# Performance work log

Hardware: AMD Instinct MI355X
Metric: run time of the kernel (lower is better)

## Reference

```python
import math
import jax, jax.numpy as jnp
from jax import lax

D_MODEL = 2048
BATCH = 1
SEQ = 16384
DEPTH = 2

ATT_HEADS = 8
ATT_QK_DIM = 64
ATT_V_DIM = 2 * ATT_QK_DIM
ATT_WIDTH = ATT_HEADS * ATT_V_DIM
Q_BLOCK = 128
ROPE_THETA = 500000.0
ROT_DIM = ATT_QK_DIM // 4
POOL_WINDOWS = (2, 4, 8, 16)
N_POOL = len(POOL_WINDOWS)
POOL_CH = 128
POOL_WIDTH = N_POOL * POOL_CH
SSM_GROUP_CH = 16
SSM_WIDTH = 512
SSM_GROUPS = SSM_WIDTH // SSM_GROUP_CH
SSM_STATE = 64
D_FF = 4 * D_MODEL
N_BRANCH = 3
DEEPNORM_ALPHA = (2.0 * DEPTH) ** 0.25
DEEPNORM_BETA = (8.0 * DEPTH) ** -0.25
LN_EPS = 1e-5

Q_COLS = ATT_HEADS * 2 * ATT_QK_DIM
K_COLS = ATT_HEADS * 2 * ATT_QK_DIM
V_COLS = ATT_HEADS * ATT_V_DIM
GATE_COLS = N_BRANCH * D_MODEL
IN_COLS = Q_COLS + K_COLS + V_COLS + POOL_WIDTH + SSM_WIDTH + GATE_COLS
SPLITS = [Q_COLS, Q_COLS + K_COLS, Q_COLS + K_COLS + V_COLS,
          Q_COLS + K_COLS + V_COLS + POOL_WIDTH,
          Q_COLS + K_COLS + V_COLS + POOL_WIDTH + SSM_WIDTH]


def layer_norm(x, g, b):
    xf = x.astype(jnp.float32)
    mu = jnp.mean(xf, axis=-1, keepdims=True)
    var = jnp.mean(jnp.square(xf - mu), axis=-1, keepdims=True)
    return ((xf - mu) * lax.rsqrt(var + LN_EPS)).astype(x.dtype) * g + b


def rotary_tables(positions):
    inv_freq = ROPE_THETA ** (-jnp.arange(0, ROT_DIM, 2, dtype=jnp.float32) / ROT_DIM)
    ang = positions.astype(jnp.float32)[..., None] * inv_freq
    return jnp.cos(ang)[:, :, None, None, :], jnp.sin(ang)[:, :, None, None, :]


def apply_partial_rotary(t, cos, sin):
    half = ROT_DIM // 2
    tr = t[..., :ROT_DIM].astype(jnp.float32)
    t1, t2 = tr[..., :half], tr[..., half:]
    rot = jnp.concatenate([t1 * cos - t2 * sin, t2 * cos + t1 * sin], axis=-1).astype(t.dtype)
    return jnp.concatenate([rot, t[..., ROT_DIM:]], axis=-1)


def diff_attention(q, k, v, lam):
    bsz, s = q.shape[0], q.shape[1]
    nb = s // Q_BLOCK
    scale = 1.0 / math.sqrt(ATT_QK_DIM)
    k1, k2 = k[..., 0, :], k[..., 1, :]
    qb1 = jnp.moveaxis(q[..., 0, :].reshape(bsz, nb, Q_BLOCK, ATT_HEADS, ATT_QK_DIM), 1, 0)
    qb2 = jnp.moveaxis(q[..., 1, :].reshape(bsz, nb, Q_BLOCK, ATT_HEADS, ATT_QK_DIM), 1, 0)
    kpos = jnp.arange(s)
    neg = jnp.finfo(jnp.float32).min

    def block(args):
        i, a1, a2 = args
        qpos = i * Q_BLOCK + jnp.arange(Q_BLOCK)
        mask = (kpos[None, :] <= qpos[:, None])[None, None]
        s1 = jnp.einsum('bqhd,bkhd->bhqk', a1, k1).astype(jnp.float32) * scale
        s2 = jnp.einsum('bqhd,bkhd->bhqk', a2, k2).astype(jnp.float32) * scale
        p1 = jax.nn.softmax(jnp.where(mask, s1, neg), axis=-1)
        p2 = jax.nn.softmax(jnp.where(mask, s2, neg), axis=-1)
        attn = (p1 - lam * p2).astype(v.dtype)
        return jnp.einsum('bhqk,bkhd->bqhd', attn, v)

    out = lax.map(block, (jnp.arange(nb), qb1, qb2))
    return jnp.moveaxis(out, 0, 1).reshape(bsz, s, ATT_HEADS, ATT_V_DIM)


def multiscale_pool(u, w_pool, pool_scale):
    bsz, s, _ = u.shape
    uf = u.astype(jnp.float32).reshape(bsz, s, N_POOL, POOL_CH)
    cs0 = jnp.concatenate([jnp.zeros((bsz, 1, N_POOL, POOL_CH), jnp.float32),
                           jnp.cumsum(uf, axis=1)], axis=1)
    t = jnp.arange(s)
    outs = []
    for g, w in enumerate(POOL_WINDOWS):
        lo = jnp.pad(cs0[:, :, g], ((0, 0), (w - 1, 0), (0, 0)))[:, :s]
        cnt = jnp.minimum(t + 1, w).astype(jnp.float32)[None, :, None]
        outs.append((cs0[:, 1:, g] - lo) / cnt - uf[:, :, g])
    pooled = jnp.stack(outs, axis=2).astype(u.dtype)
    mixed = jnp.einsum('bsgc,gcd->bsgd', pooled, w_pool)
    return mixed.reshape(bsz, s, POOL_WIDTH) * pool_scale


def s5_ssm(u, a_re, a_im, log_dt, b_re, b_im, c_re, c_im, d_skip):
    f32 = jnp.float32
    bsz, s, _ = u.shape
    uf = u.astype(f32).reshape(bsz, s, SSM_GROUPS, SSM_GROUP_CH)
    ar, ai = a_re.astype(f32), a_im.astype(f32)
    dt = jnp.exp(log_dt.astype(f32))[:, None]
    mag = jnp.exp(ar * dt)
    ab_re, ab_im = mag * jnp.cos(ai * dt), mag * jnp.sin(ai * dt)
    den = ar * ar + ai * ai
    nr, ni = ab_re - 1.0, ab_im
    f_re = (nr * ar + ni * ai) / den
    f_im = (ni * ar - nr * ai) / den
    br, bi = b_re.astype(f32), b_im.astype(f32)
    bb_re = f_re[..., None] * br - f_im[..., None] * bi
    bb_im = f_re[..., None] * bi + f_im[..., None] * br
    bu_re = jnp.einsum('bsgh,gph->bsgp', uf, bb_re)
    bu_im = jnp.einsum('bsgh,gph->bsgp', uf, bb_im)
    a_re_t = jnp.broadcast_to(ab_re, bu_re.shape)
    a_im_t = jnp.broadcast_to(ab_im, bu_im.shape)

    def combine(e1, e2):
        a1r, a1i, b1r, b1i = e1
        a2r, a2i, b2r, b2i = e2
        return (a2r * a1r - a2i * a1i, a2r * a1i + a2i * a1r,
                a2r * b1r - a2i * b1i + b2r, a2r * b1i + a2i * b1r + b2i)

    _, _, xr, xi = lax.associative_scan(combine, (a_re_t, a_im_t, bu_re, bu_im), axis=1)
    y = (jnp.einsum('bsgp,ghp->bsgh', xr, c_re.astype(f32))
         - jnp.einsum('bsgp,ghp->bsgh', xi, c_im.astype(f32))
         + d_skip.astype(f32).reshape(SSM_GROUPS, SSM_GROUP_CH) * uf)
    return y.reshape(bsz, s, SSM_WIDTH).astype(u.dtype)


def setup_inputs(seed: int = 0) -> dict:
    key = jax.random.key(seed)
    ks = jax.random.split(key, 32)
    L = DEPTH

    def nrm(k, shape, scale):
        return jax.random.normal(k, shape, jnp.float32) * scale

    n_idx = jnp.arange(SSM_STATE, dtype=jnp.float32)
    return {
        "x": nrm(ks[0], (BATCH, SEQ, D_MODEL), 1.0),
        "positions": jnp.broadcast_to(jnp.arange(SEQ, dtype=jnp.int32)[None, :], (BATCH, SEQ)),
        "ln_in_g": 1.0 + nrm(ks[1], (D_MODEL,), 0.02),
        "ln_in_b": nrm(ks[2], (D_MODEL,), 0.02),
        "w_in": nrm(ks[3], (L, D_MODEL, IN_COLS), D_MODEL ** -0.5),
        "b_gate": nrm(ks[4], (L, GATE_COLS), 0.02),
        "lam_q1": nrm(ks[5], (L, ATT_QK_DIM), 0.1),
        "lam_k1": nrm(ks[6], (L, ATT_QK_DIM), 0.1),
        "lam_q2": nrm(ks[7], (L, ATT_QK_DIM), 0.1),
        "lam_k2": nrm(ks[8], (L, ATT_QK_DIM), 0.1),
        "subln_g": 1.0 + nrm(ks[9], (L, ATT_V_DIM), 0.02),
        "pool_w": nrm(ks[10], (L, N_POOL, POOL_CH, POOL_CH), POOL_CH ** -0.5),
        "pool_scale": 1.0 + nrm(ks[11], (L, POOL_WIDTH), 0.02),
        "ssm_a_re": -0.5 * jnp.exp(nrm(ks[12], (L, SSM_GROUPS, SSM_STATE), 0.01)),
        "ssm_a_im": math.pi * n_idx + nrm(ks[13], (L, SSM_GROUPS, SSM_STATE), 0.01),
        "ssm_log_dt": jax.random.uniform(ks[14], (L, SSM_GROUPS), jnp.float32,
                                         math.log(1e-3), math.log(1e-1)),
        "ssm_b_re": nrm(ks[15], (L, SSM_GROUPS, SSM_STATE, SSM_GROUP_CH), (2.0 * SSM_GROUP_CH) ** -0.5),
        "ssm_b_im": nrm(ks[16], (L, SSM_GROUPS, SSM_STATE, SSM_GROUP_CH), (2.0 * SSM_GROUP_CH) ** -0.5),
        "ssm_c_re": nrm(ks[17], (L, SSM_GROUPS, SSM_GROUP_CH, SSM_STATE), 0.5),
        "ssm_c_im": nrm(ks[18], (L, SSM_GROUPS, SSM_GROUP_CH, SSM_STATE), 0.5),
        "ssm_d": nrm(ks[19], (L, SSM_WIDTH), 1.0),
        "glu_w": nrm(ks[20], (L, SSM_WIDTH, SSM_WIDTH), SSM_WIDTH ** -0.5),
        "glu_b": nrm(ks[21], (L, SSM_WIDTH), 0.02),
        "proj_attn": nrm(ks[22], (L, ATT_WIDTH, D_MODEL), ATT_WIDTH ** -0.5),
        "proj_pool": nrm(ks[23], (L, POOL_WIDTH, D_MODEL), POOL_WIDTH ** -0.5),
        "proj_ssm": nrm(ks[24], (L, SSM_WIDTH, D_MODEL), SSM_WIDTH ** -0.5),
        "w_out": nrm(ks[25], (L, D_MODEL, D_MODEL), DEEPNORM_BETA * D_MODEL ** -0.5),
        "ln1_g": 1.0 + nrm(ks[26], (L, D_MODEL), 0.02),
        "ln1_b": nrm(ks[27], (L, D_MODEL), 0.02),
        "w_up": nrm(ks[28], (L, D_MODEL, D_FF), D_MODEL ** -0.5),
        "w_down": nrm(ks[29], (L, D_FF, D_MODEL), DEEPNORM_BETA * D_FF ** -0.5),
        "ln2_g": 1.0 + nrm(ks[30], (L, D_MODEL), 0.02),
        "ln2_b": nrm(ks[31], (L, D_MODEL), 0.02),
    }


def reference(x, positions, ln_in_g, ln_in_b, w_in, b_gate, lam_q1, lam_k1, lam_q2, lam_k2,
              subln_g, pool_w, pool_scale, ssm_a_re, ssm_a_im, ssm_log_dt, ssm_b_re, ssm_b_im,
              ssm_c_re, ssm_c_im, ssm_d, glu_w, glu_b, proj_attn, proj_pool, proj_ssm, w_out,
              ln1_g, ln1_b, w_up, w_down, ln2_g, ln2_b):
    bsz, s, _ = x.shape
    h = layer_norm(x, ln_in_g, ln_in_b)
    cos, sin = rotary_tables(positions)
    for l in range(DEPTH):
        lam_init = 0.8 - 0.6 * math.exp(-0.3 * l)
        proj = h @ w_in[l]
        q, k, v, u_pool, u_ssm, g = jnp.split(proj, SPLITS, axis=-1)
        gates = jax.nn.sigmoid(g + b_gate[l]).reshape(bsz, s, N_BRANCH, D_MODEL)

        q = apply_partial_rotary(q.reshape(bsz, s, ATT_HEADS, 2, ATT_QK_DIM), cos, sin)
        k = apply_partial_rotary(k.reshape(bsz, s, ATT_HEADS, 2, ATT_QK_DIM), cos, sin)
        v = v.reshape(bsz, s, ATT_HEADS, ATT_V_DIM)
        f32 = jnp.float32
        lam = (jnp.exp(jnp.sum(lam_q1[l].astype(f32) * lam_k1[l].astype(f32)))
               - jnp.exp(jnp.sum(lam_q2[l].astype(f32) * lam_k2[l].astype(f32))) + lam_init)
        o = diff_attention(q, k, v, lam)
        of = o.astype(f32)
        o = (of * lax.rsqrt(jnp.mean(of * of, axis=-1, keepdims=True) + LN_EPS)).astype(x.dtype)
        y_attn = (o * subln_g[l] * (1.0 - lam_init)).reshape(bsz, s, ATT_WIDTH)

        y_pool = multiscale_pool(u_pool, pool_w[l], pool_scale[l])

        y_s = jax.nn.gelu(s5_ssm(u_ssm, ssm_a_re[l], ssm_a_im[l], ssm_log_dt[l], ssm_b_re[l],
                                 ssm_b_im[l], ssm_c_re[l], ssm_c_im[l], ssm_d[l]))
        y_ssm = y_s * jax.nn.sigmoid(y_s @ glu_w[l] + glu_b[l])

        merged = (gates[:, :, 0] * (y_attn @ proj_attn[l])
                  + gates[:, :, 1] * (y_pool @ proj_pool[l])
                  + gates[:, :, 2] * (y_ssm @ proj_ssm[l]))
        h = layer_norm(DEEPNORM_ALPHA * h + merged @ w_out[l], ln1_g[l], ln1_b[l])

        ff = jnp.square(jax.nn.relu(h @ w_up[l])) @ w_down[l]
        h = layer_norm(DEEPNORM_ALPHA * h + ff, ln2_g[l], ln2_b[l])
    return h
```

## Files before the change

### kernel.hip

```cpp
#include <hip/hip_runtime.h>
#include <hip/hip_cooperative_groups.h>
#include <hip/hip_bf16.h>
#include <cstdio>
#include <cstdint>
#include <cmath>
namespace cg = cooperative_groups;
namespace pg8 {
#define PG8_LAS __attribute__((address_space(3)))
typedef unsigned short bf16_t;
typedef short bf16x8 __attribute__((ext_vector_type(8)));
typedef float f32x4 __attribute__((ext_vector_type(4)));
typedef unsigned u32x4 __attribute__((ext_vector_type(4)));
constexpr int BM = 256, BK = 64, HALF = 128, HTB = HALF * BK * 2  , STAGE_BYTES = 8 * HTB, NXCD = 8, WGM = 8;

__host__ __device__ __forceinline__ int lds_byte(int r, int c) { const int st = (r >> 4) * 2 + (c >> 5), rr = r & 15, cc = c & 31, ob = rr * 64 + cc * 2; return st * 1024 + (ob ^ (((ob >> 9) & 1) << 5)); }
__host__ __device__ __forceinline__ void stage_rc(int b, int& R, int& C) { const int st = b / 1024, sb = b % 1024, swz = sb ^ (((sb >> 9) & 1) << 5); R = (st >> 1) * 16 + swz / 64; C = (st & 1) * 32 + (swz % 64) / 2; }
__host__ __device__ __forceinline__ int perm32(int rho) { const int n = rho >> 4, i = rho & 15; return 8 * (i >> 2) + 4 * n + (i & 3); }

struct Unit { int pm, pn; };
struct Gemm { const bf16_t* A; const bf16_t* Bt; int M, N, K; };

struct StaticOrder {
    int nM, nN, nwg, G, c;
    __host__ __device__ void init(int M, int N, int G_, int c_) { nM = M / BM; nN = N / BM; nwg = nM * nN; G = G_; c = c_; }
// ... 246 lines not shown
                        u32x4e w; w.x = cvt_pk_bf16(v0[0], v0[1]); w.y = cvt_pk_bf16(v0[2], v0[3]); w.z = cvt_pk_bf16(v1[0], v1[1]); w.w = cvt_pk_bf16(v1[2], v1[3]);
                        *(u32x4e*)(rowp + bj * HALF) = w;
                    }
                }
        }
    }
};

template <int MODE> struct EpiGen {
    static constexpr bool PERM = true, AFTER_DRAIN = false;
    bf16_t* O; int ldc; const float* vec; const bf16_t* aux; int ldaux;
    __device__ __forceinline__ void operator()(const f32x4 (&acc)[2][2][4][2], const Unit& u, int wr, int wc, int fr, int fq) const {
        int row0 = u.pm * BM + wr * 64 + fr, col0 = u.pn * BM + wc * 32 + 8 * fq; asm volatile("" : "+v"(row0));
        f32x4 bv[2][2];
        if (MODE == 0 || MODE == 1) {
#pragma unroll
            for (int bj = 0; bj < 2; ++bj)
#pragma unroll
                for (int n = 0; n < 2; ++n) bv[bj][n] = *(const f32x4*)(vec + col0 + bj * HALF + 4 * n);
        }
#pragma unroll
        for (int ai = 0; ai < 2; ++ai)
#pragma unroll
            for (int m = 0; m < 4; ++m) {
                const int row = row0 + ai * HALF + m * 16;
                bf16_t* rowp = O + (size_t)row * ldc + col0;
#pragma unroll
                for (int bj = 0; bj < 2; ++bj) {
                    f32x4 v0 = acc[ai][bj][m][0], v1 = acc[ai][bj][m][1];
                    if (MODE == 0) { v0 = v0 * bv[bj][0]; v1 = v1 * bv[bj][1]; }
                    if (MODE == 1 || MODE == 2) {
                        const u32x4e a = *(const u32x4e*)(aux + (size_t)row * ldaux + col0 + bj * HALF);
                        const f32x4 a0 = {bf_lo(a.x), bf_hi(a.x), bf_lo(a.y), bf_hi(a.y)}, a1 = {bf_lo(a.z), bf_hi(a.z), bf_lo(a.w), bf_hi(a.w)};
                        if (MODE == 1) {
                            v0 = v0 + bv[bj][0]; v1 = v1 + bv[bj][1];
#pragma unroll
                            for (int j = 0; j < 4; ++j) { v0[j] = sigmoidf_(v0[j]); v1[j] = sigmoidf_(v1[j]); }
                        }
                        v0 = v0 * a0; v1 = v1 * a1;
                    }
                    if (MODE == 3) {
#pragma unroll
                        for (int j = 0; j < 4; ++j) { const float r0 = fmaxf(v0[j], 0.f), r1 = fmaxf(v1[j], 0.f); v0[j] = r0 * r0; v1[j] = r1 * r1; }
                    }
                    u32x4e w; w.x = cvt_pk_bf16(v0[0], v0[1]); w.y = cvt_pk_bf16(v0[2], v0[3]); w.z = cvt_pk_bf16(v1[0], v1[1]); w.w = cvt_pk_bf16(v1[2], v1[3]);
                    *(u32x4e*)(rowp + bj * HALF) = w;
                }
            }
    }
};

struct EpiResid {
    static constexpr bool PERM = true, AFTER_DRAIN = false;
    float* H; int ldc; float alpha;
    __device__ __forceinline__ void operator()(const f32x4 (&acc)[2][2][4][2], const Unit& u, int wr, int wc, int fr, int fq) const {
        int row0 = u.pm * BM + wr * 64 + fr, col0 = u.pn * BM + wc * 32 + 8 * fq; asm volatile("" : "+v"(row0));
#pragma unroll
        for (int ai = 0; ai < 2; ++ai)
#pragma unroll
            for (int m = 0; m < 4; ++m) {
                float* rowp = H + (size_t)(row0 + ai * HALF + m * 16) * ldc + col0;
#pragma unroll
                for (int bj = 0; bj < 2; ++bj) {
                    f32x4* p = (f32x4*)(rowp + bj * HALF);
                    const f32x4 h0 = p[0], h1 = p[1];
                    p[0] = h0 * alpha + acc[ai][bj][m][0]; p[1] = h1 * alpha + acc[ai][bj][m][1];
                }
            }
    }
};

struct HookMerged {
    static constexpr bool ENABLED = true;
    const bf16_t* G;
    __device__ __forceinline__ void operator()(int t, f32x4 (&acc)[2][2][4][2], const Unit& u, int wr, int wc, int fr, int fq) const {
        if (t != 16 && t != 24) return;
        int goff = (t == 16) ? 0 : 2048;
        asm volatile("" : "+s"(goff));
        int row0 = u.pm * BM + wr * 64 + fr, col0 = u.pn * BM + wc * 32 + 8 * fq; asm volatile("" : "+v"(row0));
#pragma unroll
        for (int ai = 0; ai < 2; ++ai)
#pragma unroll
            for (int m = 0; m < 4; ++m) {
                const bf16_t* gp = G + (size_t)(row0 + ai * HALF + m * 16) * 6144 + goff + col0;
#pragma unroll
                for (int bj = 0; bj < 2; ++bj) {
                    const u32x4e a = *(const u32x4e*)(gp + bj * HALF), b = *(const u32x4e*)(gp + 2048 + bj * HALF);
                    f32x4 r0, r1;
                    r0[0] = bf_lo(a.x) * __builtin_amdgcn_rcpf(bf_lo(b.x)); r0[1] = bf_hi(a.x) * __builtin_amdgcn_rcpf(bf_hi(b.x));
                    r0[2] = bf_lo(a.y) * __builtin_amdgcn_rcpf(bf_lo(b.y)); r0[3] = bf_hi(a.y) * __builtin_amdgcn_rcpf(bf_hi(b.y));
                    r1[0] = bf_lo(a.z) * __builtin_amdgcn_rcpf(bf_lo(b.z)); r1[1] = bf_hi(a.z) * __builtin_amdgcn_rcpf(bf_hi(b.z));
                    r1[2] = bf_lo(a.w) * __builtin_amdgcn_rcpf(bf_lo(b.w)); r1[3] = bf_hi(a.w) * __builtin_amdgcn_rcpf(bf_hi(b.w));
                    acc[ai][bj][m][0] = acc[ai][bj][m][0] * r0; acc[ai][bj][m][1] = acc[ai][bj][m][1] * r1;
                }
                asm volatile("" ::: "memory");
            }
    }
};
}
#include <hip/hip_bf16.h>
#include <cmath>
namespace attn_body {
using bf16=__hip_bfloat16;
using bf16x8=__attribute__((ext_vector_type(8)))short;
using s16x4=__attribute__((ext_vector_type(4)))short;
using f32x16=__attribute__((ext_vector_type(16)))float;
using u32x4=__attribute__((ext_vector_type(4)))unsigned;
constexpr int SEQ=16384,D=64,DM=1024;
constexpr int NW=8,QBLK=32,QB=QBLK*NW,KVBLK=64,NQB=SEQ/QB;
constexpr int ATTN_PITCH=DM, ATTN_UNIT_ROWS=QB;
__device__ __forceinline__ int crow(int r,int hi){return (r&3)+8*(r>>2)+4*hi;}
#define SBAR() __builtin_amdgcn_sched_barrier(0)
__device__ __forceinline__ void cmask(f32x16&p0,f32x16&p1,int jb,int qrel,int hi){
  const float NEG=-INFINITY; int kb=64*jb+4*hi;
  #pragma unroll
  for(int r=0;r<16;++r){int kv=kb+(r&3)+8*(r>>2); if(kv>qrel)p0[r]=NEG; if(kv+32>qrel)p1[r]=NEG;}
}

constexpr int NSLOT=3, SLOTB=8192, VSLOTB=16384;
// ... 177 lines not shown
  #undef GAPA
  #undef GAPB
  #undef EX
  #undef VRD
  #undef KRD
  #undef VRD2
  #undef GAPB2
  #undef STEP
  #undef ENDW
  {auto rr=__builtin_amdgcn_permlane32_swap(__float_as_uint(l_reg),__float_as_uint(l_reg),false,false);l_reg=__uint_as_float(rr[0])+__uint_as_float(rr[1]);}
  if(hi==0)wsf[32+r32]=l_reg;asm volatile("s_waitcnt lgkmcnt(0)":::"memory");
  float rli[16];
  #pragma unroll
  for(int r=0;r<16;++r)rli[r]=__builtin_amdgcn_rcpf(wsf[32+crow(r,hi)]);
  bf16*Ow=O+(long)(q0+wid*QBLK)*DM+vcol;
  { bf16*stg=(bf16*)(shm+LDS_OST)+wid*4096;
    #pragma unroll
    for(int r=0;r<16;++r){const int orow=crow(r,hi);
      #pragma unroll
      for(int d0=0;d0<4;++d0)stg[orow*128+d0*32+r32]=__float2bfloat16(o[d0][r]*rli[r]);}
    asm volatile("s_waitcnt lgkmcnt(0)":::"memory");
    #pragma unroll
    for(int i=0;i<8;++i){const int row=i*4+(lane>>4),ch=lane&15; const u32x4 v=*(const u32x4*)(stg+row*128+ch*8); ATTN_STORE16(Ow+(long)row*DM+ch*8,v);} }
  asm volatile("s_waitcnt lgkmcnt(0)\n\ts_barrier":::"memory");
  #undef DMA_K
  #undef DMA_V
  #undef CMASK
  #undef START
  #undef RESC
  #undef ROT
}
constexpr int ATTN_LDS_BYTES=LDS_BYTES;
#undef SBAR
#undef WAIT_BAR
}
constexpr int S = 16384, DMODEL = 2048, DEPTH = 2, INC = 10240, DFF = 8192;
constexpr float LN_EPS = 1e-5f;
constexpr float DN_ALPHA = 1.4142135623730951f;
constexpr int NWAVES = 8, NTHREADS = 512;
constexpr int LDS_BYTES = 147456;
constexpr int NPH = 1 + 10 * DEPTH;
#ifndef MK_ONE_LAUNCH
#define MK_ONE_LAUNCH 1
#endif

typedef unsigned short bf16;
typedef unsigned v4u __attribute__((ext_vector_type(4)));
typedef unsigned v2u __attribute__((ext_vector_type(2)));
typedef float f32x4 __attribute__((ext_vector_type(4)));
#define LAS __attribute__((address_space(3)))

constexpr size_t MiB = 1u << 20;
constexpr size_t WS_WIN = 0, WS_WUP = 40 * MiB, WS_WDN = 72 * MiB, WS_WOUT = 104 * MiB, WS_PCAT = 112 * MiB, WS_GLU = 120 * MiB, WS_PBD = 120 * MiB + 512 * 1024,
                 WS_ROT = 121 * MiB, WS_CS = 122 * MiB, WS_HB = 128 * MiB, WS_Y = 192 * MiB, WS_O1 = 128 * MiB  , WS_O2 = 160 * MiB, WS_Q = 288 * MiB, WS_K = 320 * MiB, WS_V = 352 * MiB,
                 WS_UP = 384 * MiB, WS_YS = WS_UP, WS_US = 400 * MiB, WS_POOLED = 416 * MiB, WS_G = 432 * MiB, WS_END = 624 * MiB,
                 WS_MERGED = WS_Q  , WS_HID = 288 * MiB  ;

__device__ __forceinline__ unsigned f2bf(float f) { unsigned u = __builtin_bit_cast(unsigned, f); return (u + 0x7fffu + ((u >> 16) & 1u)) >> 16; }
__device__ __forceinline__ unsigned pk2(float lo, float hi) { return f2bf(lo) | (f2bf(hi) << 16); }
__device__ __forceinline__ float bflo(unsigned w) { return __uint_as_float(w << 16); }
__device__ __forceinline__ float bfhi(unsigned w) { return __uint_as_float(w & 0xffff0000u); }
__device__ __forceinline__ float wave_sum(float v) {
#pragma unroll
    for (int o = 1; o < 64; o <<= 1) v += __shfl_xor(v, o);
    return v;
}

__device__ __forceinline__ void transpose_item(const float* W, int N, bf16* WT, int ldt, int koff, LAS float* scr, int item, int lane) {
    const int nblk = N / 32, kb = item / nblk, nb = item % nblk, k0 = 64 * kb, n0 = 32 * nb;
#pragma unroll 8
    for (int i = 0; i < 32; ++i) { const int kk = 2 * i + (lane >> 5); scr[kk * 33 + (lane & 31)] = W[(size_t)(k0 + kk) * N + n0 + (lane & 31)]; }
    asm volatile("s_waitcnt lgkmcnt(0)" ::: "memory");
    const int c = lane & 7;
#pragma unroll
    for (int j = 0; j < 4; ++j) { const int n = (lane >> 3) + 8 * j; const LAS float* s = scr + (8 * c) * 33 + n;
        v4u o; o.x = pk2(s[0 * 33], s[1 * 33]); o.y = pk2(s[2 * 33], s[3 * 33]); o.z = pk2(s[4 * 33], s[5 * 33]); o.w = pk2(s[6 * 33], s[7 * 33]);
        *(v4u*)(WT + (size_t)(n0 + n) * ldt + koff + k0 + 8 * c) = o; }
    asm volatile("s_waitcnt lgkmcnt(0)" ::: "memory");
}

struct Args { const void* in[33]; float* out; unsigned char* ws; int ph_lo, ph_hi; };

__device__ __forceinline__ void convert_weights(const Args& A, int l, LAS unsigned char* lds, int gw, int NGW, int wave, int lane, int gtid, int NT) {
    unsigned char* ws = A.ws;
    LAS float* scr = (LAS float*)(lds + wave * 16384);
    const float* w_in = (const float*)A.in[4] + (size_t)l * DMODEL * INC;
    const float* w_up = (const float*)A.in[29] + (size_t)l * DMODEL * DFF;
    const float* w_dn = (const float*)A.in[30] + (size_t)l * DFF * DMODEL;
    const float* w_out = (const float*)A.in[26] + (size_t)l * DMODEL * DMODEL;
    const float* p_at = (const float*)A.in[23] + (size_t)l * 1024 * DMODEL;
    const float* p_po = (const float*)A.in[24] + (size_t)l * 512 * DMODEL;
    const float* p_ss = (const float*)A.in[25] + (size_t)l * 512 * DMODEL;
    const float* glu = (const float*)A.in[21] + (size_t)l * 512 * 512;
    const float* pool_w = (const float*)A.in[11] + (size_t)l * 4 * 128 * 128;
    constexpr int I_IN = 32 * 320, I_UP = 32 * 256, I_DN = 128 * 64, I_OUT = 32 * 64, I_PA = 16 * 64, I_PP = 8 * 64, I_PS = 8 * 64, I_GL = 8 * 16;
    constexpr int NITEMS = I_IN + I_UP + I_DN + I_OUT + I_PA + I_PP + I_PS + I_GL;
    for (int it = gw; it < NITEMS; it += NGW) {
        int r = it;
        if (r < I_IN) { transpose_item(w_in, INC, (bf16*)(ws + WS_WIN), DMODEL, 0, scr, r, lane); continue; } r -= I_IN;
        if (r < I_UP) { transpose_item(w_up, DFF, (bf16*)(ws + WS_WUP), DMODEL, 0, scr, r, lane); continue; } r -= I_UP;
        if (r < I_DN) { transpose_item(w_dn, DMODEL, (bf16*)(ws + WS_WDN), DFF, 0, scr, r, lane); continue; } r -= I_DN;
        if (r < I_OUT) { transpose_item(w_out, DMODEL, (bf16*)(ws + WS_WOUT), DMODEL, 0, scr, r, lane); continue; } r -= I_OUT;
        if (r < I_PA) { transpose_item(p_at, DMODEL, (bf16*)(ws + WS_PCAT), DMODEL, 0, scr, r, lane); continue; } r -= I_PA;
        if (r < I_PP) { transpose_item(p_po, DMODEL, (bf16*)(ws + WS_PCAT), DMODEL, 1024, scr, r, lane); continue; } r -= I_PP;
        if (r < I_PS) { transpose_item(p_ss, DMODEL, (bf16*)(ws + WS_PCAT), DMODEL, 1536, scr, r, lane); continue; } r -= I_PS;
        transpose_item(glu, 512, (bf16*)(ws + WS_GLU), 512, 0, scr, r, lane);
    }
    bf16* pbd = (bf16*)(ws + WS_PBD);
    for (int idx = gtid; idx < 512 * 512; idx += NT) { const int n = idx >> 9, k = idx & 511; const int g = n >> 7;
        const float v = (g == (k >> 7)) ? pool_w[((size_t)g * 128 + (k & 127)) * 128 + (n & 127)] : 0.f; pbd[idx] = (bf16)f2bf(v); }
}

__device__ __forceinline__ void ln_rows(const float* src, const float* gam, const float* bet, float* dstf, bf16* dstb, int gw, int NGW, int lane) {
    for (int m = gw; m < S; m += NGW) {
        const f32x4* xr = (const f32x4*)(src + (size_t)m * DMODEL) + lane;
        f32x4 v[8]; float s = 0.f;
#pragma unroll
        for (int j = 0; j < 8; ++j) { v[j] = xr[64 * j]; s += (v[j].x + v[j].y) + (v[j].z + v[j].w); }
        const float mean = wave_sum(s) * (1.f / DMODEL); float s2 = 0.f;
#pragma unroll
        for (int j = 0; j < 8; ++j) { v[j] = v[j] - mean; s2 += (v[j].x * v[j].x + v[j].y * v[j].y) + (v[j].z * v[j].z + v[j].w * v[j].w); }
        const float rstd = 1.f / sqrtf(wave_sum(s2) * (1.f / DMODEL) + LN_EPS);
        f32x4* of = (f32x4*)(dstf + (size_t)m * DMODEL) + lane; v2u* ob = (v2u*)(dstb + (size_t)m * DMODEL) + lane;
#pragma unroll
        for (int j = 0; j < 8; ++j) { const f32x4 gg = ((const f32x4*)gam)[lane + 64 * j], bb = ((const f32x4*)bet)[lane + 64 * j];
            const f32x4 o = v[j] * rstd * gg + bb; of[64 * j] = o; v2u w; w.x = pk2(o.x, o.y); w.y = pk2(o.z, o.w); ob[64 * j] = w; }
    }
}

__device__ __forceinline__ void pool_means(const bf16* UP, bf16* PO, int gtid, int NT) {
    for (int idx = gtid; idx < S * 64; idx += NT) {
        const int t = idx >> 6, ch = idx & 63, g = ch >> 4, w = 2 << g, cnt = (t + 1 < w) ? t + 1 : w;
        const bf16* p = UP + (size_t)t * 512 + ch * 8;
        const v4u c0 = *(const v4u*)p;
        float a[8] = {bflo(c0.x), bfhi(c0.x), bflo(c0.y), bfhi(c0.y), bflo(c0.z), bfhi(c0.z), bflo(c0.w), bfhi(c0.w)};
        float cur[8];
#pragma unroll
        for (int i = 0; i < 8; ++i) cur[i] = a[i];
        for (int k = 1; k < cnt; ++k) { const v4u q = *(const v4u*)(p - (size_t)k * 512);
            a[0] += bflo(q.x); a[1] += bfhi(q.x); a[2] += bflo(q.y); a[3] += bfhi(q.y); a[4] += bflo(q.z); a[5] += bfhi(q.z); a[6] += bflo(q.w); a[7] += bfhi(q.w); }
        const float inv = 1.0f / (float)cnt;
        v4u o; o.x = pk2(a[0] * inv - cur[0], a[1] * inv - cur[1]); o.y = pk2(a[2] * inv - cur[2], a[3] * inv - cur[3]);
        o.z = pk2(a[4] * inv - cur[4], a[5] * inv - cur[5]); o.w = pk2(a[6] * inv - cur[6], a[7] * inv - cur[7]);
        *(v4u*)(PO + (size_t)t * 512 + ch * 8) = o;
    }
}

__device__ __forceinline__ void attn_combine(bf16* Y, const bf16* O1, const bf16* O2, const float* subg, float lam, float lam_init, int gw, int NGW, int lane) {
    float gs[16];
#pragma unroll
    for (int i = 0; i < 16; ++i) gs[i] = subg[(lane & 7) * 16 + i] * (1.0f - lam_init);
    for (int m = gw; m < S; m += NGW) {
        v4u* yp = (v4u*)(Y + (size_t)m * 2048 + lane * 16); const v4u* ip = (const v4u*)(O1 + (size_t)m * 1024 + lane * 16); const v4u* op = (const v4u*)(O2 + (size_t)m * 1024 + lane * 16);
        const v4u a0 = ip[0], a1 = ip[1], b0 = op[0], b1 = op[1];
        const unsigned aw[8] = {a0.x, a0.y, a0.z, a0.w, a1.x, a1.y, a1.z, a1.w}, bw[8] = {b0.x, b0.y, b0.z, b0.w, b1.x, b1.y, b1.z, b1.w};
        float o[16]; float ss = 0.f;
#pragma unroll
        for (int i = 0; i < 8; ++i) { o[2 * i] = bflo(aw[i]) - lam * bflo(bw[i]); o[2 * i + 1] = bfhi(aw[i]) - lam * bfhi(bw[i]); ss += o[2 * i] * o[2 * i] + o[2 * i + 1] * o[2 * i + 1]; }
        ss += __shfl_xor(ss, 1); ss += __shfl_xor(ss, 2); ss += __shfl_xor(ss, 4);
        const float r = 1.0f / sqrtf(ss * (1.0f / 128.0f) + LN_EPS);
        unsigned w[8];
#pragma unroll
        for (int i = 0; i < 8; ++i) w[i] = pk2(o[2 * i] * r * gs[2 * i], o[2 * i + 1] * r * gs[2 * i + 1]);
        yp[0] = (v4u){w[0], w[1], w[2], w[3]}; yp[1] = (v4u){w[4], w[5], w[6], w[7]};
    }
}

struct SsmP { const float *a_re, *a_im, *log_dt, *b_re, *b_im, *c_re, *c_im, *d; };
template <bool PASSB>
__device__ __forceinline__ void ssm_pass(const SsmP P, const bf16* US, float* CS, bf16* YS, int gw, int NGW, int lane) {
    typedef float f32x2 __attribute__((ext_vector_type(2)));
    for (int it = gw; it < 64 * 32; it += NGW) {
        const int g = it & 31, sc = it >> 5, gp = g * 64 + lane;
        const float are = P.a_re[gp], aim = P.a_im[gp], dt = expf(P.log_dt[g]);
        const float mag = expf(are * dt); float sn, cs; sincosf(aim * dt, &sn, &cs);
        const float abr = mag * cs, abi = mag * sn;
        const float den = are * are + aim * aim, nr0 = abr - 1.0f, ni0 = abi;
        const float fre = (nr0 * are + ni0 * aim) / den, fim = (ni0 * are - nr0 * aim) / den;
        float Bre[16], Bim[16];
// ... 22 lines not shown
        v4u ua = up[0], ub = up[1];
#pragma unroll 1
        for (int ck = 0; ck < 4; ++ck) {
            const int t0 = sc * 256 + ck * 64;
            const unsigned ur[8] = {ua.x, ua.y, ua.z, ua.w, ub.x, ub.y, ub.z, ub.w};
            if (ck < 3) { ua = up[(size_t)(ck + 1) * 64 * 64]; ub = up[(size_t)(ck + 1) * 64 * 64 + 1]; }
            if (!PASSB) {
                for (int j = 0; j < 64; ++j) SSM_STEP(j);
            } else {
                const int tk = lane >> 4, hh = lane & 15;
                for (int jj = 0; jj < 16; ++jj) {
                    float v[64];
#pragma unroll
                    for (int k = 0; k < 4; ++k) { SSM_STEP(4 * jj + k);
#pragma unroll
                        for (int h = 0; h < 16; ++h) v[k * 16 + h] = Cre[h] * xr - Cim[h] * xi; }
#pragma unroll
                    for (int s = 0; s < 6; ++s) { const int m = 32 >> s; const bool hi_half = (lane & m) != 0;
#pragma unroll
                        for (int i = 0; i < m; ++i) { const float snd = hi_half ? v[i] : v[i + m]; const float kp = hi_half ? v[i + m] : v[i]; v[i] = kp + __shfl_xor(snd, m); } }
                    const size_t off = (size_t)(t0 + 4 * jj + tk) * 512 + g * 16 + hh;
                    const float uval = __uint_as_float((unsigned)US[off] << 16);
                    const float y = v[0] + dsk * uval;
                    const float ys = 0.5f * y * (1.0f + tanhf(0.7978845608028654f * (y + 0.044715f * y * y * y)));
                    YS[off] = (bf16)f2bf(ys);
                }
            }
        }
        if (!PASSB) ((f32x2*)CS)[(size_t)(sc * 32 + g) * 64 + lane] = (f32x2){xr, xi};
#undef SSM_STEP
    }
}

#define WSP(T, off) ((T*)(args.ws + (off)))
__device__ __forceinline__ SsmP ssm_params(const Args& args, int l) {
    return SsmP{(const float*)args.in[13] + l * 2048, (const float*)args.in[14] + l * 2048, (const float*)args.in[15] + l * 32, (const float*)args.in[16] + (size_t)l * 32768,
                (const float*)args.in[17] + (size_t)l * 32768, (const float*)args.in[18] + (size_t)l * 32768, (const float*)args.in[19] + (size_t)l * 32768, (const float*)args.in[20] + l * 512};
}
__global__ void __launch_bounds__(NTHREADS, 2) fwd_kernel(Args args) {
    extern __shared__ __attribute__((aligned(16))) unsigned char lds_raw[];
    LAS unsigned char* lds = (LAS unsigned char*)lds_raw;
    const int lo = args.ph_lo, hi = args.ph_hi;
#define IN(k) (lo <= (k) && (k) < hi)
#define SEAM(k) do { if ((k) + 1 < hi) cg::this_grid().sync(); } while (0)
#define IDS() int tid = threadIdx.x; asm volatile("" : "+v"(tid)); const int lane = tid & 63, wave = __builtin_amdgcn_readfirstlane(tid >> 6); const int G = gridDim.x, bx = blockIdx.x, vcu = (G % 8 == 0) ? (bx % 8) * (G / 8) + bx / 8 : bx; \
              const int gw = vcu * NWAVES + wave, NGW = G * NWAVES, gtid = bx * NTHREADS + tid, NT = G * NTHREADS; (void)gw; (void)NGW; (void)gtid; (void)NT; (void)lane; (void)wave; (void)vcu;

    if (IN(0)) {
        IDS();
        const int* pos = (const int*)args.in[1]; float* ROT = WSP(float, WS_ROT);
        for (int idx = gtid; idx < S * 8; idx += NT) { const int t = idx >> 3, i = idx & 7;
            const float inv = powf(500000.0f, -(float)(2 * i) / 16.0f), ang = (float)pos[t] * inv;
            ROT[t * 16 + i] = cosf(ang); ROT[t * 16 + 8 + i] = sinf(ang); }
        ln_rows((const float*)args.in[0], (const float*)args.in[2], (const float*)args.in[3], args.out, WSP(bf16, WS_HB), gw, NGW, lane);
        convert_weights(args, 0, lds, gw, NGW, wave, lane, gtid, NT);
        SEAM(0);
    }
#pragma unroll 1
    for (int l = 0; l < DEPTH; ++l) {
        const int pb = 1 + 10 * l;
        if (IN(pb + 0)) {
            const int G = gridDim.x, bx = blockIdx.x;
            pg8::Gemm g{WSP(bf16, WS_HB), WSP(const bf16, WS_WIN), S, INC, DMODEL}; pg8::StaticOrder So; So.init(S, INC, G, bx);
            pg8::EpiInProj E{WSP(bf16, WS_Q), WSP(bf16, WS_K), WSP(bf16, WS_V), WSP(bf16, WS_UP), WSP(bf16, WS_US), WSP(bf16, WS_G), (const float*)args.in[5] + (size_t)l * 6144, WSP(float, WS_ROT)};
            pg8::gemm_phase<pg8::EpiInProj, pg8::StaticOrder, pg8::NoHook, true, true>(lds, g, So, E, pg8::NoHook{});
            SEAM(pb + 0);
        }
        if (IN(pb + 1)) {
            { IDS();
              ssm_pass<false>(ssm_params(args, l), WSP(bf16, WS_US), WSP(float, WS_CS), WSP(bf16, WS_YS), gw, NGW, lane);
              pool_means(WSP(bf16, WS_UP), WSP(bf16, WS_POOLED), gtid, NT); }
            __syncthreads();
            const int G = gridDim.x, bx = blockIdx.x, vcu = (G % 8 == 0) ? (bx % 8) * (G / 8) + bx / 8 : bx;
            for (int u = vcu; u < 1024; u += G) {
                const int i = u >> 8, v = u & 255, vh = v >> 4, s = v & 15, qb = 16 * i + ((i & 1) ? 15 - s : s);
                const int head = vh >> 1, comp = vh & 1, qcol = head * 128 + comp * 64, vcol = head * 128;
                attn_body::attn_unit<8>(qcol, vcol, qb, WSP(const attn_body::bf16, WS_Q), WSP(const attn_body::bf16, WS_K), WSP(const attn_body::bf16, WS_V),
                                        WSP(attn_body::bf16, comp ? WS_O2 : WS_O1), (char*)lds_raw);
            }
            SEAM(pb + 1);
        }
        if (IN(pb + 2)) {
            IDS();
            ssm_pass<true>(ssm_params(args, l), WSP(bf16, WS_US), WSP(float, WS_CS), WSP(bf16, WS_YS), gw, NGW, lane);
            const float lam_init = 0.8f - 0.6f * expf(-0.3f * (float)l);
            const float p1 = ((const float*)args.in[6])[l * 64 + lane] * ((const float*)args.in[7])[l * 64 + lane], p2 = ((const float*)args.in[8])[l * 64 + lane] * ((const float*)args.in[9])[l * 64 + lane];
            const float lam = expf(wave_sum(p1)) - expf(wave_sum(p2)) + lam_init;
            attn_combine(WSP(bf16, WS_Y), WSP(const bf16, WS_O1), WSP(const bf16, WS_O2), (const float*)args.in[10] + l * 128, lam, lam_init, gw, NGW, lane);
            SEAM(pb + 2);
        }
        if (IN(pb + 3)) {
            const int G = gridDim.x, bx = blockIdx.x;
            {
                pg8::Gemm g{WSP(bf16, WS_YS), WSP(const bf16, WS_GLU), S, 512, 512}; pg8::StaticOrder So; So.init(S, 512, G, bx);
                pg8::EpiGen<1> E{WSP(bf16, WS_Y) + 1536, 2048, (const float*)args.in[22] + l * 512, WSP(bf16, WS_YS), 512};
                pg8::gemm_phase<pg8::EpiGen<1>, pg8::StaticOrder, pg8::NoHook, true, true>(lds, g, So, E, pg8::NoHook{});
            }
            {
                pg8::Gemm g{WSP(bf16, WS_POOLED), WSP(const bf16, WS_PBD), S, 512, 512}; pg8::StaticOrder So; So.init(S, 512, G, (bx + G / 2) % G);
                pg8::EpiGen<0> E{WSP(bf16, WS_Y) + 1024, 2048, (const float*)args.in[12] + l * 512, nullptr, 0};
                pg8::gemm_phase<pg8::EpiGen<0>, pg8::StaticOrder, pg8::NoHook, true, true>(lds, g, So, E, pg8::NoHook{});
            }
            SEAM(pb + 3);
        }
        if (IN(pb + 4)) {
            const int G = gridDim.x, bx = blockIdx.x;
            pg8::Gemm g{WSP(bf16, WS_Y), WSP(const bf16, WS_PCAT), S, DMODEL, DMODEL}; pg8::StaticOrder So; So.init(S, DMODEL, G, bx);
            pg8::EpiGen<2> E{WSP(bf16, WS_MERGED), 2048, nullptr, WSP(bf16, WS_G) + 4096, 6144};
            pg8::gemm_phase<pg8::EpiGen<2>, pg8::StaticOrder, pg8::HookMerged, true, true>(lds, g, So, E, pg8::HookMerged{WSP(bf16, WS_G)});
            SEAM(pb + 4);
        }
        if (IN(pb + 5)) {
            const int G = gridDim.x, bx = blockIdx.x;
            pg8::Gemm g{WSP(bf16, WS_MERGED), WSP(const bf16, WS_WOUT), S, DMODEL, DMODEL}; pg8::StaticOrder So; So.init(S, DMODEL, G, bx);
            pg8::EpiResid E{args.out, DMODEL, DN_ALPHA};
            pg8::gemm_phase<pg8::EpiResid, pg8::StaticOrder, pg8::NoHook, true, true>(lds, g, So, E, pg8::NoHook{});
            SEAM(pb + 5);
        }
        if (IN(pb + 6)) {
            IDS();
            ln_rows(args.out, (const float*)args.in[27] + l * DMODEL, (const float*)args.in[28] + l * DMODEL, args.out, WSP(bf16, WS_HB), gw, NGW, lane);
            SEAM(pb + 6);
        }
        if (IN(pb + 7)) {
            const int G = gridDim.x, bx = blockIdx.x;
            pg8::Gemm g{WSP(bf16, WS_HB), WSP(const bf16, WS_WUP), S, DFF, DMODEL}; pg8::StaticOrder So; So.init(S, DFF, G, bx);
            pg8::EpiGen<3> E{WSP(bf16, WS_HID), DFF, nullptr, nullptr, 0};
            pg8::gemm_phase<pg8::EpiGen<3>, pg8::StaticOrder, pg8::NoHook, true, true>(lds, g, So, E, pg8::NoHook{});
            SEAM(pb + 7);
        }
        if (IN(pb + 8)) {
            const int G = gridDim.x, bx = blockIdx.x;
            pg8::Gemm g{WSP(bf16, WS_HID), WSP(const bf16, WS_WDN), S, DMODEL, DFF}; pg8::StaticOrder So; So.init(S, DMODEL, G, bx);
            pg8::EpiResid E{args.out, DMODEL, DN_ALPHA};
            pg8::gemm_phase<pg8::EpiResid, pg8::StaticOrder, pg8::NoHook, true, true>(lds, g, So, E, pg8::NoHook{});
            SEAM(pb + 8);
        }
        if (IN(pb + 9)) {
            IDS();
            ln_rows(args.out, (const float*)args.in[31] + l * DMODEL, (const float*)args.in[32] + l * DMODEL, args.out, WSP(bf16, WS_HB), gw, NGW, lane);
            if (l + 1 < DEPTH) convert_weights(args, l + 1, lds, gw, NGW, wave, lane, gtid, NT);
            SEAM(pb + 9);
        }
    }
#undef IN
#undef SEAM
#undef IDS
}

extern "C" void kernel_launch(void* const* d_in, const int* in_sizes, int n_in, void* d_out, int out_size, void* d_ws, size_t ws_size, hipStream_t stream) {
    static int grid = 0;
    if (grid == 0) {
        if (n_in != 33 || out_size != S * DMODEL || ws_size < WS_END) { fprintf(stderr, "kernel_launch: unexpected problem (n_in %d, out %d, ws %zu < %zu)\n", n_in, out_size, ws_size, (size_t)WS_END); grid = -1; return; }
        int dev = 0, cus = 0, per_cu = 0;
        hipGetDevice(&dev); hipDeviceGetAttribute(&cus, hipDeviceAttributeMultiprocessorCount, dev);
        hipFuncSetAttribute((const void*)fwd_kernel, hipFuncAttributeMaxDynamicSharedMemorySize, LDS_BYTES);
        hipOccupancyMaxActiveBlocksPerMultiprocessor(&per_cu, (const void*)fwd_kernel, NTHREADS, LDS_BYTES);
        (void)hipGetLastError();
        if (per_cu < 1) { fprintf(stderr, "kernel_launch: occupancy query returned %d\n", per_cu); per_cu = 1; }
        grid = cus;
        if (grid > 256) grid = 256;
    }
    if (grid < 0) return;
    Args a{};
    for (int i = 0; i < 33; ++i) a.in[i] = d_in[i];
    a.out = (float*)d_out; a.ws = (unsigned char*)d_ws;
#if MK_ONE_LAUNCH
    a.ph_lo = 0; a.ph_hi = NPH;
    void* kargs[] = {&a};
    hipError_t e = hipLaunchCooperativeKernel((const void*)fwd_kernel, dim3(grid), dim3(NTHREADS), kargs, LDS_BYTES, stream);
    if (e != hipSuccess) fprintf(stderr, "cooperative launch failed: %s (grid %d)\n", hipGetErrorString(e), grid);
#else
    for (int ph = 0; ph < NPH; ++ph) { a.ph_lo = ph; a.ph_hi = ph + 1; hipLaunchKernelGGL(fwd_kernel, dim3(grid), dim3(NTHREADS), LDS_BYTES, stream, a); }
#endif
}
```

Before: 7.038 ms.

## Keep residual stream in bf16, reuse output buffer as attention scratch, widen transpose tiles

The fp32 residual stream in the output buffer is replaced by a bf16 stream held in the HB workspace. The residual GEMM epilogues now read-modify-write bf16, and the LayerNorms work in place on bf16, writing fp32 only on the final layer. The attention partial outputs O1/O2 move into the now-unused output buffer. The weight transpose uses 64x64 tiles, loaded in register batches before being written to LDS. The aim is to roughly halve residual read/write traffic and remove one fp32 stream copy, at the cost of rounding the residual to bf16 between sublayers, which loses accuracy.

```diff
diff --git a/kernel.hip b/kernel.hip
--- a/kernel.hip
+++ b/kernel.hip
@@ -322,19 +322,22 @@
 
 struct EpiResid {
     static constexpr bool PERM = true, AFTER_DRAIN = false;
-    float* H; int ldc; float alpha;
+    bf16_t* H; int ldc; float alpha;
     __device__ __forceinline__ void operator()(const f32x4 (&acc)[2][2][4][2], const Unit& u, int wr, int wc, int fr, int fq) const {
         int row0 = u.pm * BM + wr * 64 + fr, col0 = u.pn * BM + wc * 32 + 8 * fq; asm volatile("" : "+v"(row0));
 #pragma unroll
         for (int ai = 0; ai < 2; ++ai)
 #pragma unroll
             for (int m = 0; m < 4; ++m) {
-                float* rowp = H + (size_t)(row0 + ai * HALF + m * 16) * ldc + col0;
+                bf16_t* rowp = H + (size_t)(row0 + ai * HALF + m * 16) * ldc + col0;
 #pragma unroll
                 for (int bj = 0; bj < 2; ++bj) {
-                    f32x4* p = (f32x4*)(rowp + bj * HALF);
-                    const f32x4 h0 = p[0], h1 = p[1];
-                    p[0] = h0 * alpha + acc[ai][bj][m][0]; p[1] = h1 * alpha + acc[ai][bj][m][1];
+                    u32x4e* p = (u32x4e*)(rowp + bj * HALF);
+                    const u32x4e a = *p;
+                    const f32x4 h0 = {bf_lo(a.x), bf_hi(a.x), bf_lo(a.y), bf_hi(a.y)}, h1 = {bf_lo(a.z), bf_hi(a.z), bf_lo(a.w), bf_hi(a.w)};
+                    const f32x4 v0 = h0 * alpha + acc[ai][bj][m][0], v1 = h1 * alpha + acc[ai][bj][m][1];
+                    u32x4e w; w.x = cvt_pk_bf16(v0[0], v0[1]); w.y = cvt_pk_bf16(v0[2], v0[3]); w.z = cvt_pk_bf16(v1[0], v1[1]); w.w = cvt_pk_bf16(v1[2], v1[3]);
+                    *p = w;
                 }
             }
     }
@@ -618,7 +621,7 @@
 
 constexpr size_t MiB = 1u << 20;
 constexpr size_t WS_WIN = 0, WS_WUP = 40 * MiB, WS_WDN = 72 * MiB, WS_WOUT = 104 * MiB, WS_PCAT = 112 * MiB, WS_GLU = 120 * MiB, WS_PBD = 120 * MiB + 512 * 1024,
-                 WS_ROT = 121 * MiB, WS_CS = 122 * MiB, WS_HB = 128 * MiB, WS_Y = 192 * MiB, WS_O1 = 128 * MiB  , WS_O2 = 160 * MiB, WS_Q = 288 * MiB, WS_K = 320 * MiB, WS_V = 352 * MiB,
+                 WS_ROT = 121 * MiB, WS_CS = 122 * MiB, WS_HB = 128 * MiB, WS_Y = 192 * MiB, WS_Q = 288 * MiB, WS_K = 320 * MiB, WS_V = 352 * MiB,
                  WS_UP = 384 * MiB, WS_YS = WS_UP, WS_US = 400 * MiB, WS_POOLED = 416 * MiB, WS_G = 432 * MiB, WS_END = 624 * MiB,
                  WS_MERGED = WS_Q  , WS_HID = 288 * MiB  ;
 
@@ -633,14 +636,21 @@
 }
 
 __device__ __forceinline__ void transpose_item(const float* W, int N, bf16* WT, int ldt, int koff, LAS float* scr, int item, int lane) {
-    const int nblk = N / 32, kb = item / nblk, nb = item % nblk, k0 = 64 * kb, n0 = 32 * nb;
-#pragma unroll 8
-    for (int i = 0; i < 32; ++i) { const int kk = 2 * i + (lane >> 5); scr[kk * 33 + (lane & 31)] = W[(size_t)(k0 + kk) * N + n0 + (lane & 31)]; }
+    const int nblk = N / 64, kb = item / nblk, nb = item % nblk, k0 = 64 * kb, n0 = 64 * nb;
+    const float* src = W + (size_t)k0 * N + n0 + lane;
+#pragma unroll
+    for (int h = 0; h < 2; ++h) {
+        float tmp[32];
+#pragma unroll
+        for (int i = 0; i < 32; ++i) tmp[i] = src[(size_t)(32 * h + i) * N];
+#pragma unroll
+        for (int i = 0; i < 32; ++i) scr[(32 * h + i) * 65 + lane] = tmp[i];
+    }
     asm volatile("s_waitcnt lgkmcnt(0)" ::: "memory");
     const int c = lane & 7;
 #pragma unroll
-    for (int j = 0; j < 4; ++j) { const int n = (lane >> 3) + 8 * j; const LAS float* s = scr + (8 * c) * 33 + n;
-        v4u o; o.x = pk2(s[0 * 33], s[1 * 33]); o.y = pk2(s[2 * 33], s[3 * 33]); o.z = pk2(s[4 * 33], s[5 * 33]); o.w = pk2(s[6 * 33], s[7 * 33]);
+    for (int j = 0; j < 8; ++j) { const int n = (lane >> 3) + 8 * j; const LAS float* s = scr + (8 * c) * 65 + n;
+        v4u o; o.x = pk2(s[0 * 65], s[1 * 65]); o.y = pk2(s[2 * 65], s[3 * 65]); o.z = pk2(s[4 * 65], s[5 * 65]); o.w = pk2(s[6 * 65], s[7 * 65]);
         *(v4u*)(WT + (size_t)(n0 + n) * ldt + koff + k0 + 8 * c) = o; }
     asm volatile("s_waitcnt lgkmcnt(0)" ::: "memory");
 }
@@ -649,7 +659,7 @@
 
 __device__ __forceinline__ void convert_weights(const Args& A, int l, LAS unsigned char* lds, int gw, int NGW, int wave, int lane, int gtid, int NT) {
     unsigned char* ws = A.ws;
-    LAS float* scr = (LAS float*)(lds + wave * 16384);
+    LAS float* scr = (LAS float*)(lds + wave * 16640);
     const float* w_in = (const float*)A.in[4] + (size_t)l * DMODEL * INC;
     const float* w_up = (const float*)A.in[29] + (size_t)l * DMODEL * DFF;
     const float* w_dn = (const float*)A.in[30] + (size_t)l * DFF * DMODEL;
@@ -659,7 +669,7 @@
     const float* p_ss = (const float*)A.in[25] + (size_t)l * 512 * DMODEL;
     const float* glu = (const float*)A.in[21] + (size_t)l * 512 * 512;
     const float* pool_w = (const float*)A.in[11] + (size_t)l * 4 * 128 * 128;
-    constexpr int I_IN = 32 * 320, I_UP = 32 * 256, I_DN = 128 * 64, I_OUT = 32 * 64, I_PA = 16 * 64, I_PP = 8 * 64, I_PS = 8 * 64, I_GL = 8 * 16;
+    constexpr int I_IN = 32 * 160, I_UP = 32 * 128, I_DN = 128 * 32, I_OUT = 32 * 32, I_PA = 16 * 32, I_PP = 8 * 32, I_PS = 8 * 32, I_GL = 8 * 8;
     constexpr int NITEMS = I_IN + I_UP + I_DN + I_OUT + I_PA + I_PP + I_PS + I_GL;
     for (int it = gw; it < NITEMS; it += NGW) {
         int r = it;
@@ -677,7 +687,7 @@
         const float v = (g == (k >> 7)) ? pool_w[((size_t)g * 128 + (k & 127)) * 128 + (n & 127)] : 0.f; pbd[idx] = (bf16)f2bf(v); }
 }
 
-__device__ __forceinline__ void ln_rows(const float* src, const float* gam, const float* bet, float* dstf, bf16* dstb, int gw, int NGW, int lane) {
+__device__ __forceinline__ void ln_rows_in(const float* src, const float* gam, const float* bet, bf16* dstb, int gw, int NGW, int lane) {
     for (int m = gw; m < S; m += NGW) {
         const f32x4* xr = (const f32x4*)(src + (size_t)m * DMODEL) + lane;
         f32x4 v[8]; float s = 0.f;
@@ -687,10 +697,36 @@
 #pragma unroll
         for (int j = 0; j < 8; ++j) { v[j] = v[j] - mean; s2 += (v[j].x * v[j].x + v[j].y * v[j].y) + (v[j].z * v[j].z + v[j].w * v[j].w); }
         const float rstd = 1.f / sqrtf(wave_sum(s2) * (1.f / DMODEL) + LN_EPS);
-        f32x4* of = (f32x4*)(dstf + (size_t)m * DMODEL) + lane; v2u* ob = (v2u*)(dstb + (size_t)m * DMODEL) + lane;
+        v2u* ob = (v2u*)(dstb + (size_t)m * DMODEL) + lane;
 #pragma unroll
         for (int j = 0; j < 8; ++j) { const f32x4 gg = ((const f32x4*)gam)[lane + 64 * j], bb = ((const f32x4*)bet)[lane + 64 * j];
-            const f32x4 o = v[j] * rstd * gg + bb; of[64 * j] = o; v2u w; w.x = pk2(o.x, o.y); w.y = pk2(o.z, o.w); ob[64 * j] = w; }
+            const f32x4 o = v[j] * rstd * gg + bb; v2u w; w.x = pk2(o.x, o.y); w.y = pk2(o.z, o.w); ob[64 * j] = w; }
+    }
+}
+template <bool FINAL>
+__device__ __forceinline__ void ln_rows_bf(bf16* hb, const float* gam, const float* bet, float* outf, int gw, int NGW, int lane) {
+    for (int m = gw; m < S; m += NGW) {
+        v4u* xr = (v4u*)(hb + (size_t)m * DMODEL) + lane;
+        float v[32]; float s = 0.f;
+#pragma unroll
+        for (int j = 0; j < 4; ++j) { const v4u a = xr[64 * j];
+            v[8 * j + 0] = bflo(a.x); v[8 * j + 1] = bfhi(a.x); v[8 * j + 2] = bflo(a.y); v[8 * j + 3] = bfhi(a.y); v[8 * j + 4] = bflo(a.z); v[8 * j + 5] = bfhi(a.z); v[8 * j + 6] = bflo(a.w); v[8 * j + 7] = bfhi(a.w); }
+#pragma unroll
+        for (int i = 0; i < 32; ++i) s += v[i];
+        const float mean = wave_sum(s) * (1.f / DMODEL); float s2 = 0.f;
+#pragma unroll
+        for (int i = 0; i < 32; ++i) { v[i] -= mean; s2 += v[i] * v[i]; }
+        const float rstd = 1.f / sqrtf(wave_sum(s2) * (1.f / DMODEL) + LN_EPS);
+#pragma unroll
+        for (int j = 0; j < 4; ++j) {
+            const int c0 = lane * 8 + 512 * j;
+            const f32x4 g0 = *(const f32x4*)(gam + c0), g1 = *(const f32x4*)(gam + c0 + 4), b0 = *(const f32x4*)(bet + c0), b1 = *(const f32x4*)(bet + c0 + 4);
+            f32x4 o0, o1;
+#pragma unroll
+            for (int i = 0; i < 4; ++i) { o0[i] = v[8 * j + i] * rstd * g0[i] + b0[i]; o1[i] = v[8 * j + 4 + i] * rstd * g1[i] + b1[i]; }
+            if (FINAL) { f32x4* op = (f32x4*)(outf + (size_t)m * DMODEL + c0); op[0] = o0; op[1] = o1; }
+            else { v4u w; w.x = pk2(o0[0], o0[1]); w.y = pk2(o0[2], o0[3]); w.z = pk2(o1[0], o1[1]); w.w = pk2(o1[2], o1[3]); xr[64 * j] = w; }
+        }
     }
 }
 
@@ -819,7 +855,7 @@
         for (int idx = gtid; idx < S * 8; idx += NT) { const int t = idx >> 3, i = idx & 7;
             const float inv = powf(500000.0f, -(float)(2 * i) / 16.0f), ang = (float)pos[t] * inv;
             ROT[t * 16 + i] = cosf(ang); ROT[t * 16 + 8 + i] = sinf(ang); }
-        ln_rows((const float*)args.in[0], (const float*)args.in[2], (const float*)args.in[3], args.out, WSP(bf16, WS_HB), gw, NGW, lane);
+        ln_rows_in((const float*)args.in[0], (const float*)args.in[2], (const float*)args.in[3], WSP(bf16, WS_HB), gw, NGW, lane);
         convert_weights(args, 0, lds, gw, NGW, wave, lane, gtid, NT);
         SEAM(0);
     }
@@ -843,7 +879,7 @@
                 const int i = u >> 8, v = u & 255, vh = v >> 4, s = v & 15, qb = 16 * i + ((i & 1) ? 15 - s : s);
                 const int head = vh >> 1, comp = vh & 1, qcol = head * 128 + comp * 64, vcol = head * 128;
                 attn_body::attn_unit<8>(qcol, vcol, qb, WSP(const attn_body::bf16, WS_Q), WSP(const attn_body::bf16, WS_K), WSP(const attn_body::bf16, WS_V),
-                                        WSP(attn_body::bf16, comp ? WS_O2 : WS_O1), (char*)lds_raw);
+                                        (attn_body::bf16*)args.out + (comp ? (size_t)S * 1024 : 0), (char*)lds_raw);
             }
             SEAM(pb + 1);
         }
@@ -853,7 +889,7 @@
             const float lam_init = 0.8f - 0.6f * expf(-0.3f * (float)l);
             const float p1 = ((const float*)args.in[6])[l * 64 + lane] * ((const float*)args.in[7])[l * 64 + lane], p2 = ((const float*)args.in[8])[l * 64 + lane] * ((const float*)args.in[9])[l * 64 + lane];
             const float lam = expf(wave_sum(p1)) - expf(wave_sum(p2)) + lam_init;
-            attn_combine(WSP(bf16, WS_Y), WSP(const bf16, WS_O1), WSP(const bf16, WS_O2), (const float*)args.in[10] + l * 128, lam, lam_init, gw, NGW, lane);
+            attn_combine(WSP(bf16, WS_Y), (const bf16*)args.out, (const bf16*)args.out + (size_t)S * 1024, (const float*)args.in[10] + l * 128, lam, lam_init, gw, NGW, lane);
             SEAM(pb + 2);
         }
         if (IN(pb + 3)) {
@@ -880,13 +916,13 @@
         if (IN(pb + 5)) {
             const int G = gridDim.x, bx = blockIdx.x;
             pg8::Gemm g{WSP(bf16, WS_MERGED), WSP(const bf16, WS_WOUT), S, DMODEL, DMODEL}; pg8::StaticOrder So; So.init(S, DMODEL, G, bx);
-            pg8::EpiResid E{args.out, DMODEL, DN_ALPHA};
+            pg8::EpiResid E{WSP(bf16, WS_HB), DMODEL, DN_ALPHA};
             pg8::gemm_phase<pg8::EpiResid, pg8::StaticOrder, pg8::NoHook, true, true>(lds, g, So, E, pg8::NoHook{});
             SEAM(pb + 5);
         }
         if (IN(pb + 6)) {
             IDS();
-            ln_rows(args.out, (const float*)args.in[27] + l * DMODEL, (const float*)args.in[28] + l * DMODEL, args.out, WSP(bf16, WS_HB), gw, NGW, lane);
+            ln_rows_bf<false>(WSP(bf16, WS_HB), (const float*)args.in[27] + l * DMODEL, (const float*)args.in[28] + l * DMODEL, nullptr, gw, NGW, lane);
             SEAM(pb + 6);
         }
         if (IN(pb + 7)) {
@@ -899,13 +935,14 @@
         if (IN(pb + 8)) {
             const int G = gridDim.x, bx = blockIdx.x;
             pg8::Gemm g{WSP(bf16, WS_HID), WSP(const bf16, WS_WDN), S, DMODEL, DFF}; pg8::StaticOrder So; So.init(S, DMODEL, G, bx);
-            pg8::EpiResid E{args.out, DMODEL, DN_ALPHA};
+            pg8::EpiResid E{WSP(bf16, WS_HB), DMODEL, DN_ALPHA};
             pg8::gemm_phase<pg8::EpiResid, pg8::StaticOrder, pg8::NoHook, true, true>(lds, g, So, E, pg8::NoHook{});
             SEAM(pb + 8);
         }
         if (IN(pb + 9)) {
             IDS();
-            ln_rows(args.out, (const float*)args.in[31] + l * DMODEL, (const float*)args.in[32] + l * DMODEL, args.out, WSP(bf16, WS_HB), gw, NGW, lane);
+            if (l + 1 < DEPTH) ln_rows_bf<false>(WSP(bf16, WS_HB), (const float*)args.in[31] + l * DMODEL, (const float*)args.in[32] + l * DMODEL, nullptr, gw, NGW, lane);
+            else ln_rows_bf<true>(WSP(bf16, WS_HB), (const float*)args.in[31] + l * DMODEL, (const float*)args.in[32] + l * DMODEL, args.out, gw, NGW, lane);
             if (l + 1 < DEPTH) convert_weights(args, l + 1, lds, gw, NGW, wave, lane, gtid, NT);
             SEAM(pb + 9);
         }
```

After: 6.743 ms. 1.04x faster.
